# Kernel tuning notes

Measured on AMD Instinct MI355X. Metric: run time of the kernel, lower is better.

Reference implementation:

```python
import math
import jax, jax.numpy as jnp
from jax import lax
import numpy as np

D_MODEL = 1024
BATCH = 8
SEQ = 2048
DEPTH = 2

GRID_W = 64
CTX_LEN = 256
HEAD_DIM = 64
ROPE_FREQS_PER_AXIS = HEAD_DIM // 4
ROPE_BASE = 10000.0
EPS = 1e-6
FNET_GROUPS = 8
FNET_GROUP_DIM = 64
FNET_WIDTH = FNET_GROUPS * FNET_GROUP_DIM
RET_HEADS = 4
RET_QK_DIM = HEAD_DIM
RET_V_DIM = 2 * HEAD_DIM
RET_CHUNK = 128
DIFF_HEADS = 4
DIFF_QK_DIM = HEAD_DIM
DIFF_V_DIM = 2 * HEAD_DIM
Q_BLOCK = 128
N_BRANCHES = 3
N_EXPERTS = 16
EC_FACTOR = 2
EXPERT_HIDDEN = 2 * D_MODEL
N_MOD = 6
IN_WIDTHS = (FNET_WIDTH,
             RET_HEADS * RET_QK_DIM, RET_HEADS * RET_QK_DIM, RET_HEADS * RET_V_DIM, RET_HEADS * RET_V_DIM,
             DIFF_HEADS * 2 * DIFF_QK_DIM, DIFF_HEADS * 2 * DIFF_QK_DIM, DIFF_HEADS * DIFF_V_DIM,
             N_BRANCHES * D_MODEL)
IN_WIDTH = sum(IN_WIDTHS)
IN_SPLITS = tuple(int(s) for s in np.cumsum(IN_WIDTHS)[:-1])


def rms_norm(x, gain=None):
    xf = x.astype(jnp.float32)
    y = xf * lax.rsqrt(jnp.mean(xf * xf, axis=-1, keepdims=True) + EPS)
    if gain is not None:
        y = y * gain.astype(jnp.float32)
    return y.astype(x.dtype)


def head_layer_norm(o):
    mu = jnp.mean(o, axis=-1, keepdims=True)
    var = jnp.mean(jnp.square(o - mu), axis=-1, keepdims=True)
    return (o - mu) * lax.rsqrt(var + EPS)


def modulation(cvec, w_mod, b_mod):
    m = jax.nn.silu(cvec) @ w_mod + b_mod
    return jnp.split(m[..., None, :], N_MOD, axis=-1)


def adaln(h, shift, scale):
    return h * (1.0 + scale) + shift


def axial_rope(rows):
    row = jnp.repeat(jnp.arange(rows, dtype=jnp.float32), GRID_W)
    col = jnp.tile(jnp.arange(GRID_W, dtype=jnp.float32), rows)
    inv = ROPE_BASE ** (-jnp.arange(ROPE_FREQS_PER_AXIS, dtype=jnp.float32) / ROPE_FREQS_PER_AXIS)
    ang = jnp.concatenate([row[:, None] * inv, col[:, None] * inv], axis=-1)
    return jnp.cos(ang), jnp.sin(ang)


def apply_rope(x, cos, sin):
    shape = (cos.shape[0],) + (1,) * (x.ndim - 3) + (cos.shape[-1],)
    c = cos.reshape(shape).astype(x.dtype)
    s = sin.reshape(shape).astype(x.dtype)
    x1, x2 = jnp.split(x, 2, axis=-1)
    return jnp.concatenate([x1 * c - x2 * s, x2 * c + x1 * s], axis=-1)


def mixer_inputs(h, w_in, q_gain, k_gain, rope):
    B, N, _ = h.shape
    fo, rq, rk, rv, rg, dq, dk, dv, gates = jnp.split(h @ w_in, IN_SPLITS, axis=-1)
    rq = rq.reshape(B, N, RET_HEADS, RET_QK_DIM) * (RET_QK_DIM ** -0.5)
    rk = rk.reshape(B, N, RET_HEADS, RET_QK_DIM)
    rv = rv.reshape(B, N, RET_HEADS, RET_V_DIM)
    dq = rms_norm(dq.reshape(B, N, DIFF_HEADS, 2, DIFF_QK_DIM), q_gain)
    dk = rms_norm(dk.reshape(B, N, DIFF_HEADS, 2, DIFF_QK_DIM), k_gain)
    dv = dv.reshape(B, N, DIFF_HEADS, DIFF_V_DIM)
    if rope is not None:
        cos, sin = rope
        rq, rk = apply_rope(rq, cos, sin), apply_rope(rk, cos, sin)
        dq, dk = apply_rope(dq, cos, sin), apply_rope(dk, cos, sin)
    return fo, (rq, rk, rv, rg), (dq, dk, dv), gates


def fourier_mix(u):
    B, N, _ = u.shape
    g = u.reshape(B, N, FNET_GROUPS, FNET_GROUP_DIM).astype(jnp.float32)
    f = jnp.fft.fft2(g, axes=(1, 3), norm='ortho').real
    return f.reshape(B, N, FNET_WIDTH).astype(u.dtype)


def retention_scan(q, k, v, log_gamma, state0, include_diag):
    B, N, H, _ = q.shape
    dv = v.shape[-1]
    n_chunks = N // RET_CHUNK

    def to_chunks(t):
        return t.astype(jnp.float32).reshape(B, n_chunks, RET_CHUNK, H, t.shape[-1]).transpose(1, 0, 3, 2, 4)

    qc, kc, vc = to_chunks(q), to_chunks(k), to_chunks(v)
    lg = log_gamma.astype(jnp.float32)
    pos = jnp.arange(RET_CHUNK, dtype=jnp.float32)
    rel = pos[:, None] - pos[None, :]
    keep = (rel >= 0) if include_diag else (rel > 0)
    intra_decay = jnp.where(keep, jnp.exp(lg[:, None, None] * jnp.maximum(rel, 0.0)), 0.0)
    q_decay = jnp.exp(lg[:, None] * (pos + 1.0))[..., None]
    k_decay = jnp.exp(lg[:, None] * (RET_CHUNK - 1.0 - pos))[..., None]
    chunk_decay = jnp.exp(lg * RET_CHUNK)[:, None, None]

    def step(state, blk):
        qb, kb, vb = blk
        scores = jnp.einsum('bhid,bhjd->bhij', qb, kb) * intra_decay
        out = (jnp.einsum('bhij,bhje->bhie', scores, vb)
               + jnp.einsum('bhid,bhde->bhie', qb * q_decay, state))
        state = state * chunk_decay + jnp.einsum('bhjd,bhje->bhde', kb * k_decay, vb)
        return state, out

    state, out = lax.scan(step, state0.astype(jnp.float32), (qc, kc, vc))
    return out.transpose(1, 0, 3, 2, 4).reshape(B, N, H, dv), state


def bidirectional_retention(q, k, v, decays, state_f, state_b):
    out_f, s_f = retention_scan(q, k, v, decays[0], state_f, True)
    out_b, s_b = retention_scan(q[:, ::-1], k[:, ::-1], v[:, ::-1], decays[1], state_b, False)
    return out_f + out_b[:, ::-1], s_f, s_b


def retention_final_states(k, v, decays):
    N = k.shape[1]
    pos = jnp.arange(N, dtype=jnp.float32)
    lg = decays.astype(jnp.float32)
    w_f = jnp.exp(lg[0][None, :] * (N - 1.0 - pos)[:, None])
    w_b = jnp.exp(lg[1][None, :] * pos[:, None])
    kf, vf = k.astype(jnp.float32), v.astype(jnp.float32)
    s_f = jnp.einsum('nh,bnhd,bnhe->bhde', w_f, kf, vf)
    s_b = jnp.einsum('nh,bnhd,bnhe->bhde', w_b, kf, vf)
    return s_f, s_b


def retention_output(o, rg):
    B, N = o.shape[:2]
    return head_layer_norm(o).reshape(B, N, -1).astype(rg.dtype) * jax.nn.silu(rg)


def diff_attention_block(q, k, v, lam):
    s = jnp.einsum('bqhcd,bkhcd->bhcqk', q, k).astype(jnp.float32) * (DIFF_QK_DIM ** -0.5)
    p = jax.nn.softmax(s, axis=-1)
    a = p[:, :, 0] - lam * p[:, :, 1]
    return jnp.einsum('bhqk,bkhe->bqhe', a.astype(v.dtype), v)


def blockwise_diff_attention(q, k, v, lam):
    B, N = q.shape[:2]
    nq = N // Q_BLOCK
    qb = jnp.moveaxis(q.reshape((B, nq, Q_BLOCK) + q.shape[2:]), 1, 0)
    out = lax.map(lambda blk: diff_attention_block(blk, k, v, lam), qb)
    return jnp.moveaxis(out, 0, 1).reshape(B, N, DIFF_HEADS, DIFF_V_DIM)


def diff_output(o, lam_init):
    B, N = o.shape[:2]
    return (rms_norm(o) * (1.0 - lam_init)).reshape(B, N, -1)


def merge_branches(fo, ro, do, gate_logits, w_fo, w_ro, w_do, w_o):
    g_f, g_r, g_d = jnp.split(jax.nn.sigmoid(gate_logits), N_BRANCHES, axis=-1)
    return (g_f * (fo @ w_fo) + g_r * (ro @ w_ro) + g_d * (do @ w_do)) @ w_o


def expert_choice_moe(h, w_router, w_gate, w_up, w_down):
    B, N, D = h.shape
    cap = EC_FACTOR * N // N_EXPERTS
    aff = jax.nn.softmax((h @ w_router).astype(jnp.float32), axis=-1)
    top_w, top_idx = lax.top_k(jnp.swapaxes(aff, 1, 2), cap)
    xs = jax.vmap(lambda hb, ib: hb[ib])(h, top_idx)
    hid = jax.nn.silu(jnp.einsum('becd,edf->becf', xs, w_gate)) * jnp.einsum('becd,edf->becf', xs, w_up)
    ye = jnp.einsum('becf,efd->becd', hid, w_down) * top_w[..., None].astype(h.dtype)
    return jax.vmap(lambda ib, yb: jnp.zeros((N, D), yb.dtype).at[ib.reshape(-1)].add(yb.reshape(-1, D)))(top_idx, ye)


def setup_inputs(seed: int = 0) -> dict:
    key = jax.random.key(seed)
    ks = jax.random.split(key, 24)

    def normal(k, shape, scale):
        return jax.random.normal(k, shape, jnp.float32) * scale

    base_decay = jnp.asarray(np.log(1.0 - 2.0 ** (-5.0 - np.arange(RET_HEADS))), jnp.float32)
    mix_width = FNET_WIDTH
    return {
        'x': normal(ks[0], (BATCH, SEQ, D_MODEL), 1.0),
        'c': normal(ks[1], (BATCH, D_MODEL), 1.0),
        'ctx': normal(ks[2], (BATCH, CTX_LEN, D_MODEL), 1.0),
        'c_ctx': normal(ks[3], (D_MODEL,), 1.0),
        'w_mod': normal(ks[4], (DEPTH, D_MODEL, N_MOD * D_MODEL), 0.5 * D_MODEL ** -0.5),
        'b_mod': normal(ks[5], (DEPTH, N_MOD * D_MODEL), 0.02),
        'g_attn': 1.0 + normal(ks[6], (DEPTH, D_MODEL), 0.02),
        'g_ffn': 1.0 + normal(ks[7], (DEPTH, D_MODEL), 0.02),
        'w_in': normal(ks[8], (DEPTH, D_MODEL, IN_WIDTH), D_MODEL ** -0.5),
        'ret_decay': base_decay * (1.0 + normal(ks[9], (DEPTH, 2, RET_HEADS), 0.05)),
        'diff_qn': 1.0 + normal(ks[10], (DEPTH, DIFF_QK_DIM), 0.02),
        'diff_kn': 1.0 + normal(ks[11], (DEPTH, DIFF_QK_DIM), 0.02),
        'diff_lambda': normal(ks[12], (DEPTH, 4, DIFF_QK_DIM), 0.1),
        'w_fnet_o': normal(ks[13], (DEPTH, mix_width, D_MODEL), mix_width ** -0.5),
        'w_ret_o': normal(ks[14], (DEPTH, RET_HEADS * RET_V_DIM, D_MODEL), (RET_HEADS * RET_V_DIM) ** -0.5),
        'w_diff_o': normal(ks[15], (DEPTH, DIFF_HEADS * DIFF_V_DIM, D_MODEL), (DIFF_HEADS * DIFF_V_DIM) ** -0.5),
        'w_out': normal(ks[16], (DEPTH, D_MODEL, D_MODEL), D_MODEL ** -0.5),
        'w_router': normal(ks[17], (DEPTH, D_MODEL, N_EXPERTS), D_MODEL ** -0.5),
        'w_exp_gate': normal(ks[18], (DEPTH, N_EXPERTS, D_MODEL, EXPERT_HIDDEN), D_MODEL ** -0.5),
        'w_exp_up': normal(ks[19], (DEPTH, N_EXPERTS, D_MODEL, EXPERT_HIDDEN), D_MODEL ** -0.5),
        'w_exp_down': normal(ks[20], (DEPTH, N_EXPERTS, EXPERT_HIDDEN, D_MODEL), EXPERT_HIDDEN ** -0.5),
    }


def reference(x, c, ctx, c_ctx, w_mod, b_mod, g_attn, g_ffn, w_in, ret_decay, diff_qn, diff_kn, diff_lambda,
              w_fnet_o, w_ret_o, w_diff_o, w_out, w_router, w_exp_gate, w_exp_up, w_exp_down):
    B, N, _ = x.shape
    ROWS = N // GRID_W
    rope = axial_rope(ROWS)
    xc = ctx
    zero_state = jnp.zeros((B, RET_HEADS, RET_QK_DIM, RET_V_DIM), jnp.float32)
    for layer in range(DEPTH):
        last = layer == DEPTH - 1
        lam_init = 0.8 - 0.6 * math.exp(-0.3 * layer)
        lq1, lk1, lq2, lk2 = diff_lambda[layer].astype(jnp.float32)
        lam = jnp.exp(jnp.sum(lq1 * lk1)) - jnp.exp(jnp.sum(lq2 * lk2)) + lam_init
        mx = modulation(c, w_mod[layer], b_mod[layer])
        mc = modulation(c_ctx, w_mod[layer], b_mod[layer])
        decays = ret_decay[layer]
        branch_w = (w_fnet_o[layer], w_ret_o[layer], w_diff_o[layer], w_out[layer])
        moe_w = (w_router[layer], w_exp_gate[layer], w_exp_up[layer], w_exp_down[layer])

        hc = adaln(rms_norm(xc, g_attn[layer]), mc[0], mc[1])
        fc, (rqc, rkc, rvc, rgc), (dqc, dkc, dvc), gates_c = mixer_inputs(hc, w_in[layer], diff_qn[layer], diff_kn[layer], None)
        if last:
            s_f, s_b = retention_final_states(rkc, rvc, decays)
        else:
            ro_c, s_f, s_b = bidirectional_retention(rqc, rkc, rvc, decays, zero_state, zero_state)
            do_c = diff_attention_block(dqc, dkc, dvc, lam)
            mix_c = merge_branches(fourier_mix(fc), retention_output(ro_c, rgc), diff_output(do_c, lam_init), gates_c, *branch_w)
            xc_next = xc + mc[2] * mix_c
            h2c = adaln(rms_norm(xc_next, g_ffn[layer]), mc[3], mc[4])
            xc_next = xc_next + mc[5] * expert_choice_moe(h2c, *moe_w)

        h = adaln(rms_norm(x, g_attn[layer]), mx[0], mx[1])
# ... rest of the reference not shown
```

## Files before the change

kernel.hip:

```cpp
#include <hip/hip_runtime.h>
#include <cstdio>
#include <cstdint>

#ifndef PROBE_MASK
#define PROBE_MASK 0
#endif
#ifndef MK_MULTI_LAUNCH
#define MK_MULTI_LAUNCH 0
#endif

#define GAS __attribute__((address_space(1)))
#define LAS __attribute__((address_space(3)))
typedef unsigned short bf16;
typedef short bf16x8 __attribute__((ext_vector_type(8)));
typedef short s16x4 __attribute__((ext_vector_type(4)));
typedef float f32x4 __attribute__((ext_vector_type(4)));
typedef float f32x16 __attribute__((ext_vector_type(16)));
typedef unsigned u32x4 __attribute__((ext_vector_type(4)));
typedef unsigned u32x2 __attribute__((ext_vector_type(2)));
typedef float f32x2_t __attribute__((ext_vector_type(2)));
typedef __bf16 bf16x2_t __attribute__((ext_vector_type(2)));

constexpr int D = 1024, NB = 8, SEQ = 2048, CTX = 256, DEPTH = 2, GRIDW = 64;
constexpr int TC = NB * CTX, TL = NB * SEQ, TA = TC + TL;
// ... 488 lines not shown
struct EpiMerge {
    static constexpr bool PERM = true;
    const bf16* PROJ; bf16* MIXB; int row_off;
    __device__ __forceinline__ void operator()(Acc& acc, const Unit& u, int wr, int wc, int fr, int fq) const {
        const int row0 = row_off + u.pm * 256 + wr * 64 + fr, col0 = u.pn * 256 + wc * 32 + 8 * fq, seg = u.tag;
#pragma unroll
        for (int ai = 0; ai < 2; ++ai)
#pragma unroll
            for (int m = 0; m < 4; ++m) { const size_t row = (size_t)(row0 + ai * 128 + m * 16);
#pragma unroll
                for (int bj = 0; bj < 2; ++bj) { const int col = col0 + bj * 128;
                    const u32x4 ga = *(const u32x4*)(PROJ + row * NPROJ + C_GATE + seg * 1024 + col);
                    float f[8];
                    if (seg < 2) { const u32x4 gb = *(const u32x4*)(PROJ + row * NPROJ + C_GATE + (seg + 1) * 1024 + col);
#pragma unroll
                        for (int q = 0; q < 4; ++q) { f[2 * q] = bflo(ga[q]) * __builtin_amdgcn_rcpf(bflo(gb[q])); f[2 * q + 1] = bfhi(ga[q]) * __builtin_amdgcn_rcpf(bfhi(gb[q])); }
                    } else {
#pragma unroll
                        for (int q = 0; q < 4; ++q) { f[2 * q] = bflo(ga[q]); f[2 * q + 1] = bfhi(ga[q]); }
                    }
                    f32x4 v0 = acc[ai][bj][m][0], v1 = acc[ai][bj][m][1];
                    v0 = v0 * (f32x4){f[0], f[1], f[2], f[3]}; v1 = v1 * (f32x4){f[4], f[5], f[6], f[7]};
                    if (seg < 2) { acc[ai][bj][m][0] = v0; acc[ai][bj][m][1] = v1; }
                    else { u32x4 w; w.x = pk2(v0[0], v0[1]); w.y = pk2(v0[2], v0[3]); w.z = pk2(v1[0], v1[1]); w.w = pk2(v1[2], v1[3]);
                        *(u32x4*)(MIXB + row * D + col) = w; acc[ai][bj][m][0] = (f32x4){0.f, 0.f, 0.f, 0.f}; acc[ai][bj][m][1] = (f32x4){0.f, 0.f, 0.f, 0.f}; } }
                asm volatile("" ::: "memory"); }
    }
};
struct EpiOut {
    static constexpr bool PERM = false;
    const float* base_ctx; const float* base_lat; float* XR; const float* mod2; int row_off;
    __device__ __forceinline__ void operator()(Acc& acc, const Unit& u, int wr, int wc, int fr, int fq) const {
        const int row0 = row_off + u.pm * 256 + wr * 64 + fr, col0 = u.pn * 256 + wc * 32 + 4 * fq;
        const int v = vec_of_row(row_off + u.pm * 256);
        f32x4 mv[2][2];
#pragma unroll
        for (int bj = 0; bj < 2; ++bj)
#pragma unroll
            for (int n = 0; n < 2; ++n) mv[bj][n] = *(const f32x4*)(mod2 + (size_t)v * 6144 + col0 + bj * 128 + n * 16);
#pragma unroll
        for (int ai = 0; ai < 2; ++ai)
#pragma unroll
            for (int m = 0; m < 4; ++m) { const int row = row0 + ai * 128 + m * 16;
                const float* bp = row < TC ? base_ctx + (size_t)row * D : base_lat + (size_t)(row - TC) * D; float* op = XR + (size_t)row * D;
#pragma unroll
                for (int bj = 0; bj < 2; ++bj)
#pragma unroll
                    for (int n = 0; n < 2; ++n) { const int c = col0 + bj * 128 + n * 16; *(f32x4*)(op + c) = *(const f32x4*)(bp + c) + mv[bj][n] * acc[ai][bj][m][n]; } }
        pg8::zero_acc(acc);
    }
};
struct EpiGU {
    static constexpr bool PERM = true;
    bf16* HID;
    __device__ __forceinline__ void operator()(Acc& acc, const Unit& u, int wr, int wc, int fr, int fq) const {
        const int row0 = u.pm * 256 + wr * 64 + fr, col0 = u.pn * 128 + wc * 32 + 8 * fq;
#pragma unroll
        for (int ai = 0; ai < 2; ++ai)
#pragma unroll
            for (int m = 0; m < 4; ++m) { float h[8];
#pragma unroll
                for (int n = 0; n < 2; ++n)
#pragma unroll
                    for (int j = 0; j < 4; ++j) { const float g = acc[ai][0][m][n][j], up = acc[ai][1][m][n][j]; h[4 * n + j] = siluf_(g) * up; }
                u32x4 w; w.x = pk2(h[0], h[1]); w.y = pk2(h[2], h[3]); w.z = pk2(h[4], h[5]); w.w = pk2(h[6], h[7]);
                *(u32x4*)(HID + (size_t)(row0 + ai * 128 + m * 16) * EH + col0) = w; }
        pg8::zero_acc(acc);
    }
};
struct EpiDown {
    static constexpr bool PERM = true;
    bf16* YE; const float* topw;
    __device__ __forceinline__ void operator()(Acc& acc, const Unit& u, int wr, int wc, int fr, int fq) const {
        const int row0 = u.pm * 256 + wr * 64 + fr, col0 = u.pn * 256 + wc * 32 + 8 * fq;
#pragma unroll
        for (int ai = 0; ai < 2; ++ai)
#pragma unroll
            for (int m = 0; m < 4; ++m) { const int row = row0 + ai * 128 + m * 16; const float tw = topw[row];
#pragma unroll
                for (int bj = 0; bj < 2; ++bj) { const f32x4 v0 = acc[ai][bj][m][0] * tw, v1 = acc[ai][bj][m][1] * tw;
                    u32x4 w; w.x = pk2(v0[0], v0[1]); w.y = pk2(v0[2], v0[3]); w.z = pk2(v1[0], v1[1]); w.w = pk2(v1[2], v1[3]);
                    *(u32x4*)(YE + (size_t)row * D + col0 + bj * 128) = w; } }
        pg8::zero_acc(acc);
    }
};

struct SchedInproj {
    int G, c, ncc; const char* HB; const char* WT;
    __device__ __forceinline__ bool next(int i, Unit& u) const {
        const long L = (long)i * G + c; int pm, pn;
        if (L < 64 * 28) { pg8::grid_order(L, 64, 28, pm, pn); pm += 8; }
        else { if (!pg8::grid_order(L - 64 * 28, 8, ncc, pm, pn)) return false; if (ncc == 7) pn = pn < 3 ? pn + 1 : pn + 5; }
        const size_t tile = (size_t)256 * D * 2;
        if (pn < 24) { u.pm = pm; u.pn = pn; u.A = HB + pm * tile; u.B = WT + pn * tile; u.tag = (pn < 2 || (pn >= 6 && pn < 10)) ? 2 : (pn >= 12 ? 1 : 0); }
        else { u.pm = pn - 24; u.pn = pm; u.A = WT + (size_t)(24 + pn - 24) * tile; u.B = HB + pm * tile; u.tag = 3; }
        return true; }
};
struct EpiInproj {
    static constexpr bool PERM = true;
    bf16* PROJ; bf16* GT; bf16* GTC; const float* rc; const float* rs; const float* qn; const float* kn;
    __device__ __forceinline__ void operator()(Acc& acc, const Unit& u, int wr, int wc, int fr, int fq) const {
        if (u.tag == 3) { EpiGT E{GT, GTC}; E(acc, u, wr, wc, fr, fq); return; }
        if (u.tag < 2) { EpiBf16 E{PROJ, NPROJ, u.tag == 1 ? 0 : 1000}; E(acc, u, wr, wc, fr, fq); return; }
        const int tile = u.pn; const bool is_d = tile >= 6, is_q = (tile == 0 || tile == 6 || tile == 7);
        f32x4 g1[2], g2[2];
        if (is_d) { const float* G = is_q ? qn : kn;
#pragma unroll
            for (int n = 0; n < 2; ++n) { g1[n] = *(const f32x4*)(G + 8 * fq + 4 * n); g2[n] = *(const f32x4*)(G + 32 + 8 * fq + 4 * n); } }
        const int row0 = u.pm * 256 + wr * 64 + fr; const bool lat = u.pm >= 8;
#pragma unroll
        for (int ai = 0; ai < 2; ++ai)
#pragma unroll
            for (int m = 0; m < 4; ++m) { const int row = row0 + ai * 128 + m * 16;
                f32x4 x1[2] = {acc[ai][0][m][0], acc[ai][0][m][1]}, x2[2] = {acc[ai][1][m][0], acc[ai][1][m][1]};
                if (is_d) {
                    float ss = 0.f;
#pragma unroll
                    for (int n = 0; n < 2; ++n) ss += (x1[n][0] * x1[n][0] + x1[n][1] * x1[n][1]) + (x1[n][2] * x1[n][2] + x1[n][3] * x1[n][3]) + (x2[n][0] * x2[n][0] + x2[n][1] * x2[n][1]) + (x2[n][2] * x2[n][2] + x2[n][3] * x2[n][3]);
                    ss += __shfl_xor(ss, 16); ss += __shfl_xor(ss, 32);
                    const float rinv = __builtin_amdgcn_rsqf(ss * (1.0f / 64.0f) + EPS);
#pragma unroll
                    for (int n = 0; n < 2; ++n) { x1[n] = x1[n] * rinv * g1[n]; x2[n] = x2[n] * rinv * g2[n]; }
                } else if (tile == 0) {
#pragma unroll
                    for (int n = 0; n < 2; ++n) { x1[n] = x1[n] * 0.125f; x2[n] = x2[n] * 0.125f; }
                }
                f32x4 o1[2], o2[2];
                if (lat) { const int pos = (row - TC) & (SEQ - 1);
#pragma unroll
                    for (int n = 0; n < 2; ++n) { const f32x4 c = *(const f32x4*)(rc + pos * 32 + 8 * fq + 4 * n), sn = *(const f32x4*)(rs + pos * 32 + 8 * fq + 4 * n);
                        o1[n] = x1[n] * c - x2[n] * sn; o2[n] = x2[n] * c + x1[n] * sn; }
                } else { o1[0] = x1[0]; o1[1] = x1[1]; o2[0] = x2[0]; o2[1] = x2[1]; }
                if (is_d && is_q) { const float k = 0.125f * LOG2E;
#pragma unroll
                    for (int n = 0; n < 2; ++n) { o1[n] = o1[n] * k; o2[n] = o2[n] * k; } }
                bf16* dst = PROJ + (size_t)row * NPROJ + tile * 256 + 64 * wc + 8 * fq;
                u32x4 w; w.x = pk2(o1[0][0], o1[0][1]); w.y = pk2(o1[0][2], o1[0][3]); w.z = pk2(o1[1][0], o1[1][1]); w.w = pk2(o1[1][2], o1[1][3]); *(u32x4*)dst = w;
                w.x = pk2(o2[0][0], o2[0][1]); w.y = pk2(o2[0][2], o2[0][3]); w.z = pk2(o2[1][0], o2[1][1]); w.w = pk2(o2[1][2], o2[1][3]); *(u32x4*)(dst + 32) = w;
                asm volatile("" ::: "memory"); }
        pg8::zero_acc(acc);
    }
};
__device__ __forceinline__ void phase_inproj(Frame& F, int layer) {
    const float* rc = (const float*)(F.ws + WS_ROPE);
    SchedInproj S{F.G, (int)blockIdx.x, layer == DEPTH - 1 ? 7 : 28, (const char*)(F.ws + WS_HB), (const char*)(F.ws + WS_WIN + layer * WIN_L)};
    EpiInproj E{(bf16*)(F.ws + WS_PROJ), (bf16*)(F.ws + WS_GT), (bf16*)(F.ws + WS_GTC), rc, rc + SEQ * 32, inp(F, IN_QN) + layer * 64, inp(F, IN_KN) + layer * 64};
    pg8::gemm_phase(F.lds, F.tid, D, S, E);
}

namespace att {
constexpr int KPITCH = 144, VPITCH = 320, KC_BYTES = 64 * KPITCH, V_BYTES = 64 * VPITCH, BUF_BYTES = 2 * KC_BYTES + V_BYTES;
constexpr int SCR_OFF = 2 * BUF_BYTES;
constexpr int QW_OFF = SCR_OFF + 8 * 256;
__device__ __forceinline__ int crow(int r, int hi) { return (r & 3) + 8 * (r >> 2) + 4 * hi; }
__device__ __forceinline__ s16x4 vtr(const LAS unsigned char* p) { typedef short v4i16_t __attribute__((ext_vector_type(4))); return __builtin_bit_cast(s16x4, __builtin_amdgcn_ds_read_tr16_b64_v4i16((LAS v4i16_t*)p)); }

struct UnitDesc {
    int mode;
    int qrow0;
    int qpos0;
    int h;
    int krowA, ntA;
    int krowB, ntB;
    int kindB;
    int nseq;
    int outrow0;
    float lgf, lgb;
    float lam, scale_out;
};

__device__ __forceinline__ void unit(const Frame& F, const UnitDesc& u) {
    LAS unsigned char* lds = F.lds;
    const int tid = F.tid, lane = F.lane, wid = F.wave, r32 = lane & 31, hi = lane >> 5;
    const bf16* PROJ = (const bf16*)(F.ws + WS_PROJ);
    const bool diff = u.mode == 0;
    const int comp = diff ? (wid >> 2) : 0;
    const int qoff = diff ? 32 * (wid & 3) : 32 * wid;
    const int kcol = diff ? C_DK + u.h * 128 : C_RK + u.h * 64, vcol = diff ? C_DV + u.h * 128 : C_RV + u.h * 128;
    const int qcol = diff ? C_DQ + u.h * 128 + comp * 64 : C_RQ + u.h * 64;
    const int NT = u.ntA + u.ntB;
    bf16x8 qf[4];
    { const bf16* qp = PROJ + (size_t)(u.qrow0 + qoff + r32) * NPROJ + qcol + 8 * hi;
#pragma unroll
      for (int s = 0; s < 4; ++s) qf[s] = *(const bf16x8*)(qp + 16 * s); }
    f32x16 o[4];
#pragma unroll
    for (int d = 0; d < 4; ++d) o[d] = (f32x16){};
    float lsum = 0.f;
    u32x4 kreg[2], vreg[2];
    auto tile_row = [&](int t) { return t < u.ntA ? u.krowA + 64 * t : u.krowB + 64 * (t - u.ntA); };
    auto load_tile = [&](int t) {
        const int row0 = tile_row(t);
#pragma unroll
        for (int i = 0; i < 2; ++i) { const int cid = tid + 512 * i, key = cid >> 4, c16 = cid & 15;
            vreg[i] = *(const u32x4*)(PROJ + (size_t)(row0 + key) * NPROJ + vcol + c16 * 8);
            if (diff) kreg[i] = *(const u32x4*)(PROJ + (size_t)(row0 + key) * NPROJ + kcol + c16 * 8); }
        if (!diff) { const int key = tid >> 3, c8 = tid & 7; kreg[0] = *(const u32x4*)(PROJ + (size_t)(row0 + key) * NPROJ + kcol + c8 * 8); }
    };
    auto store_tile = [&](int buf) {
        LAS unsigned char* b = lds + buf * BUF_BYTES;
#pragma unroll
        for (int i = 0; i < 2; ++i) { const int cid = tid + 512 * i, key = cid >> 4, c16 = cid & 15;
            *(LAS u32x4*)(b + 2 * KC_BYTES + key * VPITCH + c16 * 16) = vreg[i];
            if (diff) *(LAS u32x4*)(b + (c16 >> 3) * KC_BYTES + key * KPITCH + (c16 & 7) * 16) = kreg[i]; }
        if (!diff) { const int key = tid >> 3, c8 = tid & 7; *(LAS u32x4*)(b + key * KPITCH + c8 * 16) = kreg[0]; }
    };
    load_tile(0); store_tile(0);
    __syncthreads();
    const int qpos = u.qpos0 + qoff + r32;
    for (int t = 0; t < NT; ++t) {
        if (t + 1 < NT) load_tile(t + 1);
        const LAS unsigned char* b = lds + (t & 1) * BUF_BYTES;
        const LAS unsigned char* kb = b + comp * KC_BYTES + r32 * KPITCH + hi * 16;
        u32x4 pw[4];
        const bool segB = t >= u.ntA; const int j0 = 64 * (segB ? t - u.ntA : t);
#pragma unroll
        for (int kh = 0; kh < 2; ++kh) {
            f32x16 sc = (f32x16){};
#pragma unroll
            for (int s = 0; s < 4; ++s) { const bf16x8 kf = *(const LAS bf16x8*)(kb + kh * 32 * KPITCH + s * 32); sc = __builtin_amdgcn_mfma_f32_32x32x16_bf16(kf, qf[s], sc, 0, 0, 0); }
            if (diff) {
#pragma unroll
                for (int r = 0; r < 16; ++r) sc[r] = __builtin_amdgcn_exp2f(sc[r]);
                float a = 0.f;
#pragma unroll
                for (int r = 0; r < 16; ++r) a += sc[r];
                lsum += a;
            } else if (!segB || u.kindB == 0) {
#pragma unroll
                for (int r = 0; r < 16; ++r) { const int d = qpos - (j0 + 32 * kh + crow(r, hi)); sc[r] *= __builtin_amdgcn_exp2f((float)d * (d >= 0 ? u.lgf : -u.lgb)); }
            } else {
#pragma unroll
                for (int r = 0; r < 16; ++r) { const int na = j0 + 32 * kh + crow(r, hi);
                    sc[r] *= __builtin_amdgcn_exp2f((float)(qpos + CTX - na) * u.lgf) + __builtin_amdgcn_exp2f((float)(u.nseq - qpos + na) * u.lgb); }
            }
            pw[2 * kh] = (u32x4){pk2(sc[0], sc[1]), pk2(sc[2], sc[3]), pk2(sc[4], sc[5]), pk2(sc[6], sc[7])};
            pw[2 * kh + 1] = (u32x4){pk2(sc[8], sc[9]), pk2(sc[10], sc[11]), pk2(sc[12], sc[13]), pk2(sc[14], sc[15])};
            __builtin_amdgcn_sched_barrier(0);
        }
        const LAS unsigned char* vb = b + 2 * KC_BYTES + (4 * hi + ((lane & 15) >> 2)) * VPITCH + ((lane >> 4) & 1) * 32 + (lane & 3) * 8;
        __builtin_amdgcn_sched_barrier(0);
#pragma unroll
        for (int dvb = 0; dvb < 4; ++dvb) {
#pragma unroll
            for (int ks = 0; ks < 4; ++ks) {
                const s16x4 lo = vtr(vb + ks * 16 * VPITCH + dvb * 64), hi4 = vtr(vb + ks * 16 * VPITCH + 8 * VPITCH + dvb * 64);
                const bf16x8 vf = (bf16x8){lo[0], lo[1], lo[2], lo[3], hi4[0], hi4[1], hi4[2], hi4[3]};
                o[dvb] = __builtin_amdgcn_mfma_f32_32x32x16_bf16(__builtin_bit_cast(bf16x8, pw[ks]), vf, o[dvb], 0, 0, 0);
            }
            __builtin_amdgcn_sched_barrier(0);
        }
        if (t + 1 < NT) store_tile((t + 1) & 1);
        __syncthreads();
    }
    LAS float* wsf = (LAS float*)(lds + SCR_OFF) + wid * 64;
    int lz = lane; asm volatile("" : "+v"(lz));
    const int r32e = lz & 31, hie = lz >> 5;
    if (diff) {
        lsum += __shfl_xor(lsum, 32);
        if (hie == 0) wsf[r32e] = __builtin_amdgcn_rcpf(lsum);
        LDS_WAIT();
        float rl[16];
#pragma unroll
        for (int r = 0; r < 16; ++r) rl[r] = wsf[crow(r, hie)];
        LAS float* XC = (LAS float*)lds;
        if (comp == 1) {
#pragma unroll
            for (int r = 0; r < 16; ++r) { const int q = qoff + crow(r, hie);
#pragma unroll
                for (int d = 0; d < 4; ++d) XC[q * 128 + 32 * d + r32e] = o[d][r] * rl[r] * u.lam; }
        }
        __syncthreads();
        if (comp == 0) {
            float ss[16];
#pragma unroll
            for (int r = 0; r < 16; ++r) { const int q = qoff + crow(r, hie); float a = 0.f;
#pragma unroll
                for (int d = 0; d < 4; ++d) { const float v = o[d][r] * rl[r] - XC[q * 128 + 32 * d + r32e]; o[d][r] = v; a += v * v; }
                ss[r] = a; }
#pragma unroll
            for (int r = 0; r < 16; ++r) { float a = ss[r]; a += __shfl_xor(a, 1); a += __shfl_xor(a, 2); a += __shfl_xor(a, 4); a += __shfl_xor(a, 8); a += __shfl_xor(a, 16);
                ss[r] = u.scale_out * __builtin_amdgcn_rsqf(a * (1.0f / 128.0f) + EPS); }
            bf16* DO = (bf16*)(F.ws + WS_FO + 2 * MIX_ONE);
#pragma unroll
            for (int r = 0; r < 16; ++r) { bf16* op = DO + (size_t)(u.outrow0 + qoff + crow(r, hie)) * 512 + u.h * 128 + r32e;
#pragma unroll
                for (int d = 0; d < 4; ++d) op[32 * d] = (bf16)f2bf(o[d][r] * ss[r]); }
        }
    } else {
        bf16* RO = (bf16*)(F.ws + WS_FO + 1 * MIX_ONE);
#pragma unroll
        for (int r = 0; r < 16; ++r) {
            float a = (o[0][r] + o[1][r]) + (o[2][r] + o[3][r]);
            a += __shfl_xor(a, 1); a += __shfl_xor(a, 2); a += __shfl_xor(a, 4); a += __shfl_xor(a, 8); a += __shfl_xor(a, 16);
            const float mu = a * (1.0f / 128.0f); float q = 0.f;
#pragma unroll
            for (int d = 0; d < 4; ++d) { const float v = o[d][r] - mu; o[d][r] = v; q += v * v; }
            q += __shfl_xor(q, 1); q += __shfl_xor(q, 2); q += __shfl_xor(q, 4); q += __shfl_xor(q, 8); q += __shfl_xor(q, 16);
            const float rstd = __builtin_amdgcn_rsqf(q * (1.0f / 128.0f) + EPS);
            const size_t row = (size_t)(u.outrow0 + qoff + crow(r, hie));
            const bf16* gp = PROJ + row * NPROJ + C_RG + u.h * 128 + r32e; bf16* op = RO + row * 512 + u.h * 128 + r32e;
#pragma unroll
            for (int d = 0; d < 4; ++d) { const float g = bf2f(gp[32 * d]); op[32 * d] = (bf16)f2bf(o[d][r] * rstd * siluf_(g)); }
        }
    }
    __syncthreads();
}
}

constexpr int NDFT_CU = 128;

__device__ __forceinline__ void phase_mixers(Frame& F, int layer, int rep) {
    const bool last = layer == DEPTH - 1;
#if !defined(ONLY_SUB) || ONLY_SUB == 1
    if ((int)blockIdx.x < NDFT_CU && F.G > NDFT_CU) {
        {
            SchedGrid S{SEQ / 256, 4096 / 256, NDFT_CU, (int)blockIdx.x, (const char*)(F.ws + WS_DFTL), (const char*)(F.ws + WS_GT), (size_t)256 * 4096 * 2, (size_t)256 * 4096 * 2, 0, 0};
            EpiDFT E{(bf16*)(F.ws + WS_FO), SEQ, TC};
            pg8::gemm_phase(F.lds, F.tid, 4096, S, E);
        }
        if (!last) {
            SchedGrid S{1, 4096 / 256, NDFT_CU, (int)blockIdx.x, (const char*)(F.ws + WS_DFTC), (const char*)(F.ws + WS_GTC), (size_t)256 * 512 * 2, (size_t)256 * 512 * 2, 0, 0};
            EpiDFT E{(bf16*)(F.ws + WS_FO), CTX, 0};
            pg8::gemm_phase(F.lds, F.tid, 512, S, E);
        }
    }
#endif
#if defined(ONLY_SUB) && ONLY_SUB == 1
    return;
#endif
    const int nunits = last ? 768 : 864;
    const float lam = lam_of(F, layer), so = 1.0f - lam_init_of(layer);
    unsigned* qctr = F.ctl + CW_QUEUE + 64 * (layer + 2 * rep);
    volatile LAS unsigned* qw = (volatile LAS unsigned*)(F.lds + att::QW_OFF);
    const bool solo = F.G <= NDFT_CU;
    (void)solo;
    for (;;) {
        if (F.tid == 0) *qw = __hip_atomic_fetch_add(qctr, 1u, RLX_AGENT);
        __syncthreads();
        const int i = (int)*qw;
        __syncthreads();
        if (i >= nunits) break;
        att::UnitDesc u{};
        u.lam = lam; u.scale_out = so;
        if (i < 512) { const int b = i >> 6, h = (i >> 4) & 3, qb = i & 15; u.mode = 0; u.h = h; u.qrow0 = TC + b * SEQ + qb * 128; u.qpos0 = qb * 128; u.krowA = TC + b * SEQ; u.ntA = 32; u.krowB = b * CTX; u.ntB = 4; }
        else if (i < 768) { const int j = i - 512, b = j >> 5, h = (j >> 3) & 3, qb = j & 7; u.mode = 1; u.h = h; u.qrow0 = TC + b * SEQ + qb * 256; u.qpos0 = qb * 256; u.krowA = TC + b * SEQ; u.ntA = 32; u.krowB = b * CTX; u.ntB = 4; u.kindB = 1; u.nseq = SEQ; }
        else if (i < 832) { const int j = i - 768, b = j >> 3, h = (j >> 1) & 3, qb = j & 1; u.mode = 0; u.h = h; u.qrow0 = b * CTX + qb * 128; u.qpos0 = qb * 128; u.krowA = b * CTX; u.ntA = 4; u.krowB = 0; u.ntB = 0; }
        else { const int j = i - 832, b = j >> 2, h = j & 3; u.mode = 1; u.h = h; u.qrow0 = b * CTX; u.qpos0 = 0; u.krowA = b * CTX; u.ntA = 4; u.krowB = 0; u.ntB = 0; u.kindB = 0; u.nseq = CTX; }
        u.outrow0 = u.qrow0;
        if (u.mode == 1) { u.lgf = inp(F, IN_RDEC)[(layer * 2 + 0) * 4 + u.h] * LOG2E; u.lgb = inp(F, IN_RDEC)[(layer * 2 + 1) * 4 + u.h] * LOG2E; }
        att::unit(F, u);
    }
}

__device__ __forceinline__ void phase_merge(Frame& F, int layer) {
    const int row_off = layer == DEPTH - 1 ? TC : 0, M = TA - row_off;
    SchedMerge S{M / 256, D / 256, F.G, (int)blockIdx.x, (const char*)(F.ws + WS_FO) + (size_t)row_off * 512 * 2, (const char*)(F.ws + WS_WFO + (size_t)layer * 3 * WMG_ONE), MIX_ONE, WMG_ONE, (size_t)256 * 512 * 2, (size_t)256 * 512 * 2};
    EpiMerge E{(const bf16*)(F.ws + WS_PROJ), (bf16*)(F.ws + WS_MIXB), row_off};
    pg8::gemm_phase(F.lds, F.tid, 512, S, E);
}
__device__ __forceinline__ void phase_outproj(Frame& F, int layer) {
    const int row_off = layer == DEPTH - 1 ? TC : 0, M = TA - row_off;
    SchedGrid S{M / 256, D / 256, F.G, (int)blockIdx.x, (const char*)(F.ws + WS_MIXB) + (size_t)row_off * D * 2, (const char*)(F.ws + WS_WOUT + layer * WOUT_L), (size_t)256 * D * 2, (size_t)256 * D * 2, 0, 0};
    const float* XR = (const float*)(F.ws + WS_XR);
    EpiOut E{layer == 0 ? inp(F, IN_CTX) : XR, layer == 0 ? inp(F, IN_X) : XR + (size_t)TC * D, (float*)(F.ws + WS_XR), (const float*)(F.ws + WS_MOD) + (size_t)layer * 9 * 6144 + 2 * 1024, row_off};
    pg8::gemm_phase(F.lds, F.tid, D, S, E);
}

__device__ __forceinline__ void phase_norm2(Frame& F, int layer) {
    const int gw = F.vcu * 8 + F.wave, NGW = F.G * 8, lane = F.lane, tid = F.tid;
    LAS float* wr_t = (LAS float*)F.lds;
    const float* wrt = inp(F, IN_WROUTER) + (size_t)layer * D * NE;
    for (int i = tid; i < D * NE; i += 512) { const int k = i >> 4, e = i & 15; wr_t[e * 1024 + k] = wrt[i]; }
    __syncthreads();
    const int r_lo = layer == DEPTH - 1 ? TC : 0;
    const float* XR = (const float*)(F.ws + WS_XR); bf16* HB = (bf16*)(F.ws + WS_HB); float* AFF = (float*)(F.ws + WS_AFF);
    for (int r = r_lo + gw; r < TA; r += NGW) {
        const int v = vec_of_row(r);
        f32x4 x[4];
#pragma unroll
        for (int j = 0; j < 4; ++j) x[j] = *(const f32x4*)(XR + (size_t)r * D + 4 * lane + 256 * j);
        float ss = 0.f;
#pragma unroll
        for (int j = 0; j < 4; ++j) ss += (x[j].x * x[j].x + x[j].y * x[j].y) + (x[j].z * x[j].z + x[j].w * x[j].w);
        const float rinv = __builtin_amdgcn_rsqf(wave_sum(ss) * (1.0f / D) + EPS);
        const float* g = inp(F, IN_GFFN) + (size_t)layer * D; const float* sh = mod_ptr(F, layer, v, 3); const float* scl = mod_ptr(F, layer, v, 4);
#pragma unroll
        for (int j = 0; j < 4; ++j) { const int k = 4 * lane + 256 * j; const f32x4 gv = *(const f32x4*)(g + k), sv = *(const f32x4*)(sh + k), cv = *(const f32x4*)(scl + k);
            x[j] = (x[j] * rinv * gv) * (cv + 1.0f) + sv;
            u32x2 w; w.x = pk2(x[j].x, x[j].y); w.y = pk2(x[j].z, x[j].w); *(u32x2*)(HB + (size_t)r * D + k) = w; }
        float mine = 0.f;
#pragma unroll
        for (int eg = 0; eg < 4; ++eg) {
            float a[4];
#pragma unroll
            for (int q = 0; q < 4; ++q) { float t = 0.f;
#pragma unroll
                for (int j = 0; j < 4; ++j) { const f32x4 w = *(const LAS f32x4*)(wr_t + (4 * eg + q) * 1024 + 4 * lane + 256 * j); t += (x[j].x * w.x + x[j].y * w.y) + (x[j].z * w.z + x[j].w * w.w); }
                a[q] = t; }
#pragma unroll
            for (int o = 1; o < 64; o <<= 1) {
#pragma unroll
                for (int q = 0; q < 4; ++q) a[q] += __shfl_xor(a[q], o); }
#pragma unroll
            for (int q = 0; q < 4; ++q) mine = (lane == 4 * eg + q) ? a[q] : mine;
            asm volatile("" ::: "memory");
        }
        float mx = mine;
        mx = fmaxf(mx, __shfl_xor(mx, 1)); mx = fmaxf(mx, __shfl_xor(mx, 2)); mx = fmaxf(mx, __shfl_xor(mx, 4)); mx = fmaxf(mx, __shfl_xor(mx, 8));
        const float ex = __expf(mine - mx); float den = ex;
        den += __shfl_xor(den, 1); den += __shfl_xor(den, 2); den += __shfl_xor(den, 4); den += __shfl_xor(den, 8);
        if (lane < 16) AFF[(size_t)r * 16 + lane] = ex * __builtin_amdgcn_rcpf(den);
    }
    __syncthreads();
}

__device__ __forceinline__ void phase_topk(Frame& F, int layer) {
    const bool last = layer == DEPTH - 1; const int tid = F.tid, lane = F.lane, wave = F.wave;
    const int RPE = last ? 2048 : 2304, lat_off = last ? 0 : 256;
    LAS unsigned* part = (LAS unsigned*)F.lds;
    LAS unsigned* cntG = part + 16;
    LAS unsigned* cntE = cntG + 32;
    LAS int* lst = (LAS int*)(cntE + 32);
    const float* AFF = (const float*)(F.ws + WS_AFF); int* INV = (int*)(F.ws + WS_INV); float* TOPW = (float*)(F.ws + WS_TOPW);
    const bf16* HB = (const bf16*)(F.ws + WS_HB); bf16* XS = (bf16*)(F.ws + WS_XS);
    const int nitems = last ? 128 : 256;
    for (int item = F.vcu; item < nitems; item += F.G) {
        int n, C, tokrow0, e, slot0;
        if (item < 128) { const int b = item >> 4; e = item & 15; n = SEQ; C = 256; tokrow0 = TC + b * SEQ; slot0 = e * RPE + lat_off + b * 256; }
        else { const int be = item - 128, b = be >> 4; e = be & 15; n = CTX; C = 32; tokrow0 = b * CTX; slot0 = e * RPE + b * 32; }
        float v[4]; unsigned key[4];
#pragma unroll
        for (int q = 0; q < 4; ++q) { const int i = tid + 512 * q; v[q] = i < n ? AFF[(size_t)(tokrow0 + i) * 16 + e] : 0.f; key[q] = __builtin_bit_cast(unsigned, v[q]); }
        unsigned t = 0u;
        for (int bit = 30; bit >= 0; --bit) {
            const unsigned cand = t | (1u << bit); unsigned c = 0u;
#pragma unroll
            for (int q = 0; q < 4; ++q) c += (unsigned)__builtin_popcountll(__ballot(key[q] >= cand));
            if (lane == 0) part[(bit & 1) * 8 + wave] = c;
            __syncthreads();
            unsigned tot = 0u;
#pragma unroll
            for (int w = 0; w < 8; ++w) tot += part[(bit & 1) * 8 + w];
            if (tot >= (unsigned)C) t = cand;
        }
        unsigned long long bg[4], be_[4];
#pragma unroll
        for (int q = 0; q < 4; ++q) { bg[q] = __ballot(key[q] > t); be_[q] = __ballot(key[q] == t && key[q] != 0u);
            if (lane == 0) { cntG[q * 8 + wave] = (unsigned)__builtin_popcountll(bg[q]); cntE[q * 8 + wave] = (unsigned)__builtin_popcountll(be_[q]); } }
        __syncthreads();
        unsigned totG = 0u, baseG[4] = {0u, 0u, 0u, 0u}, baseE[4] = {0u, 0u, 0u, 0u}; unsigned runG = 0u, runE = 0u;
#pragma unroll
        for (int q = 0; q < 4; ++q)
#pragma unroll
            for (int w = 0; w < 8; ++w) { const unsigned g = cntG[q * 8 + w], ee = cntE[q * 8 + w]; if (w == wave) { baseG[q] = runG; baseE[q] = runE; } runG += g; runE += ee; }
        totG = runG;
        const unsigned need = (unsigned)C - totG;
        const unsigned long long lt = (1ull << lane) - 1ull;
#pragma unroll
        for (int q = 0; q < 4; ++q) { const int i = tid + 512 * q;
            if (i < n) {
                const bool g = (bg[q] >> lane) & 1ull, eq = (be_[q] >> lane) & 1ull;
                const unsigned myG = baseG[q] + (unsigned)__builtin_popcountll(bg[q] & lt), myE = baseE[q] + (unsigned)__builtin_popcountll(be_[q] & lt);
                int sl = -1;
                if (g) sl = (int)myG; else if (eq && myE < need) sl = (int)(totG + myE);
                const int R = sl >= 0 ? slot0 + sl : -1;
                INV[(size_t)(tokrow0 + i) * 16 + e] = R;
                if (sl >= 0) { TOPW[R] = v[q]; lst[sl] = i; }
            } }
        __syncthreads();
        for (int sidx = wave; sidx < C; sidx += 8) { const int i = lst[sidx];
            const u32x4* src = (const u32x4*)(HB + (size_t)(tokrow0 + i) * D); u32x4* dst = (u32x4*)(XS + (size_t)(slot0 + sidx) * D);
            const u32x4 a = src[lane], bq = src[lane + 64]; dst[lane] = a; dst[lane + 64] = bq; }
        __syncthreads();
    }
}

__device__ __forceinline__ void phase_gateup(Frame& F, int layer) {
    const int RPE = layer == DEPTH - 1 ? 2048 : 2304;
    SchedGrid S{NE * RPE / 256, 4096 / 256, F.G, (int)blockIdx.x, (const char*)(F.ws + WS_XS), (const char*)(F.ws + WS_WGU), (size_t)256 * D * 2, (size_t)256 * D * 2, RPE / 256, WGU_E};
    EpiGU E{(bf16*)(F.ws + WS_HID)};
    pg8::gemm_phase(F.lds, F.tid, D, S, E);
}
__device__ __forceinline__ void phase_down(Frame& F, int layer) {
    const int RPE = layer == DEPTH - 1 ? 2048 : 2304;
    SchedGrid S{NE * RPE / 256, D / 256, F.G, (int)blockIdx.x, (const char*)(F.ws + WS_HID), (const char*)(F.ws + WS_WD), (size_t)256 * EH * 2, (size_t)256 * EH * 2, RPE / 256, WD_E};
    EpiDown E{(bf16*)(F.ws + WS_YE), (const float*)(F.ws + WS_TOPW)};
    pg8::gemm_phase(F.lds, F.tid, EH, S, E);
}

constexpr int NPHASE = 1 + 10 * DEPTH + 1;
__global__ void __launch_bounds__(512, 2) mk_fwd(Args args) {
    extern __shared__ __attribute__((aligned(16))) unsigned char lds_raw[];
    Frame F;
    F.lds = (LAS unsigned char*)lds_raw; F.MISC = (volatile LAS unsigned*)(F.lds + MISC_OFF);
    F.tid = threadIdx.x; F.lane = F.tid & 63; F.wave = __builtin_amdgcn_readfirstlane(F.tid >> 6);
    F.G = gridDim.x; { const int bx = blockIdx.x; F.vcu = (F.G % 8 == 0) ? (bx % 8) * (F.G / 8) + bx / 8 : bx; }
    F.ws = args.ws; F.ctl = (unsigned*)(args.ws + WS_CTL); F.out = args.out;
    for (int u = F.tid; u < (LDS_BYTES - LDSCTL_OFF) / 4; u += 512) ((LAS unsigned*)(F.lds + LDSCTL_OFF))[u] = 0u;
    __syncthreads();
    XcdBarrier bar; bar.bar = F.ctl + CW_BAR; bar.x = 0; bar.st = nullptr;
    const bool multi = (args.ph_hi - args.ph_lo) > 1;
    if (multi) bar = xcd_barrier_post(F.ctl + CW_BAR, F.MISC + 8);
    for (int ph = args.ph_lo; ph < args.ph_hi; ++ph) {
        const int layer = (ph - 1) / 10, k = (ph == 0) ? 10 : (ph == NPHASE - 1) ? 12 : (ph - 1) % 10;
        int reps = 1 + ((PROBE_MASK >> k) & 1);
        if (k == 0 && layer > 0 && (PROBE_MASK & 2048)) reps = 2;
        for (int rep = 0; rep < reps; ++rep) {
            { unsigned long long w = (unsigned long long)args.ws; asm volatile("" : "+s"(w)); F.ws = (unsigned char*)w; F.ctl = (unsigned*)(F.ws + WS_CTL); }
            { unsigned long long kp = (unsigned long long)__builtin_amdgcn_kernarg_segment_ptr(); asm volatile("" : "+s"(kp)); F.karg = (const void __attribute__((address_space(4)))*)kp; }
            { int l = (int)__builtin_amdgcn_mbcnt_hi(~0u, __builtin_amdgcn_mbcnt_lo(~0u, 0u)); asm volatile("" : "+v"(l)); F.lane = l; F.tid = F.wave * 64 + l; }
#ifdef ONLY_PHASE
            if (k != ONLY_PHASE) continue;
#endif
            switch (k) {
                case 10: phase_prologue(F); break;
                case 12: phase_norm(F, DEPTH); break;
                case 0: if (rep == 0) phase_norm(F, layer); if (layer > 0) convert_expert_weights(F, layer); break;
                case 1: phase_inproj(F, layer); break;
                case 2: break;
                case 3: phase_mixers(F, layer, rep); break;
                case 4: phase_merge(F, layer); break;
                case 5: if (rep == 0) phase_outproj(F, layer); break;
                case 6: phase_norm2(F, layer); break;
                case 7: phase_topk(F, layer); break;
                case 8: phase_gateup(F, layer); break;
                default: phase_down(F, layer); break;
            }
            if (rep + 1 < reps || ph + 1 < args.ph_hi) xcd_barrier(bar);
        }
    }
}

extern "C" void kernel_launch(void* const* d_in, const int* in_sizes, int n_in, void* d_out, int out_size, void* d_ws, size_t ws_size, hipStream_t stream) {
    static int grid = 0;
    if (grid == 0) {
        if (n_in != 21 || out_size != TL * D || ws_size < WS_END) { fprintf(stderr, "kernel_launch: unexpected shapes (n_in %d, out %d, ws %zu need %zu)\n", n_in, out_size, ws_size, (size_t)WS_END); grid = -1; return; }
        int dev = 0, cus = 0, per_cu = 0;
        if (hipGetDevice(&dev) != hipSuccess || hipDeviceGetAttribute(&cus, hipDeviceAttributeMultiprocessorCount, dev) != hipSuccess) { grid = -1; return; }
        if (hipFuncSetAttribute((const void*)mk_fwd, hipFuncAttributeMaxDynamicSharedMemorySize, LDS_BYTES) != hipSuccess) { fprintf(stderr, "kernel_launch: hipFuncSetAttribute failed\n"); grid = -1; return; }
        if (hipOccupancyMaxActiveBlocksPerMultiprocessor(&per_cu, (const void*)mk_fwd, 512, LDS_BYTES) != hipSuccess || per_cu < 1) { fprintf(stderr, "kernel_launch: occupancy query says %d\n", per_cu); per_cu = 1; }
        (void)hipGetLastError();
        grid = cus * (per_cu >= 1 ? 1 : 1);
        if (grid % 8 != 0 || grid <= NDFT_CU) fprintf(stderr, "kernel_launch: unusual grid %d\n", grid);
    }
    if (grid < 0) return;
    (void)hipMemsetAsync((char*)d_ws + WS_CTL, 0, CTL_BYTES, stream);
    Args a{};
    for (int i = 0; i < 21; ++i) a.in[i] = (const float*)d_in[i];
    a.out = (float*)d_out; a.ws = (unsigned char*)d_ws;
#if MK_MULTI_LAUNCH
    for (int ph = 0; ph < NPHASE; ++ph) { a.ph_lo = ph; a.ph_hi = ph + 1; hipLaunchKernelGGL(mk_fwd, dim3(grid), dim3(512), LDS_BYTES, stream, a); }
#else
    a.ph_lo = 0; a.ph_hi = NPHASE;
    void* kargs[] = {&a};
    hipError_t e = hipLaunchCooperativeKernel((const void*)mk_fwd, dim3(grid), dim3(512), kargs, LDS_BYTES, stream);
    if (e != hipSuccess) fprintf(stderr, "kernel_launch: cooperative launch failed: %s (grid %d)\n", hipGetErrorString(e), grid);
#endif
}
```

Before: 3.366 ms.

## Compute retention chunk states in a separate phase and reuse them for cross-chunk terms

Adds a phase in the previously empty slot that computes decay-weighted K^T V states per 256-token block and head, in both directions, and writes them to a workspace buffer. Latent retention units then combine these states with decay weights and apply them to the queries with MFMA, and attend only to their own block instead of scanning all 36 key tiles. This replaces quadratic-in-sequence work with a chunkwise-recurrent form. The cost is an extra phase with a grid barrier, fp32 state traffic, and bf16 rounding of the states.

```diff
diff --git a/kernel.hip b/kernel.hip
--- a/kernel.hip
+++ b/kernel.hip
@@ -664,6 +664,7 @@
 constexpr int KPITCH = 144, VPITCH = 320, KC_BYTES = 64 * KPITCH, V_BYTES = 64 * VPITCH, BUF_BYTES = 2 * KC_BYTES + V_BYTES;
 constexpr int SCR_OFF = 2 * BUF_BYTES;
 constexpr int QW_OFF = SCR_OFF + 8 * 256;
+constexpr int S_OFF = 81920, S_BYTES = 128 * KPITCH;
 __device__ __forceinline__ int crow(int r, int hi) { return (r & 3) + 8 * (r >> 2) + 4 * hi; }
 __device__ __forceinline__ s16x4 vtr(const LAS unsigned char* p) { typedef short v4i16_t __attribute__((ext_vector_type(4))); return __builtin_bit_cast(s16x4, __builtin_amdgcn_ds_read_tr16_b64_v4i16((LAS v4i16_t*)p)); }
 
@@ -679,6 +680,7 @@
     int outrow0;
     float lgf, lgb;
     float lam, scale_out;
+    int cross, bh, blk;
 };
 
 __device__ __forceinline__ void unit(const Frame& F, const UnitDesc& u) {
@@ -699,6 +701,43 @@
 #pragma unroll
     for (int d = 0; d < 4; ++d) o[d] = (f32x16){};
     float lsum = 0.f;
+    if (!diff && u.cross) {
+        const float* LB = (const float*)(F.ws + WS_LBUF) + (size_t)u.bh * 9 * 2 * 64 * 128;
+        const int dv = tid & 127, dg = tid >> 7, c = u.blk;
+        float sf[16], sb[16];
+#pragma unroll
+        for (int k = 0; k < 16; ++k) { sf[k] = 0.f; sb[k] = 0.f; }
+        for (int bp = 0; bp < 9; ++bp) {
+            const float wf = bp == 8 ? __builtin_amdgcn_exp2f(u.lgf * 256.f * (float)c) : (bp < c ? __builtin_amdgcn_exp2f(u.lgf * 256.f * (float)(c - 1 - bp)) : 0.f);
+            const float wb = bp == 8 ? __builtin_amdgcn_exp2f(u.lgb * 256.f * (float)(7 - c)) : (bp > c ? __builtin_amdgcn_exp2f(u.lgb * 256.f * (float)(bp - c - 1)) : 0.f);
+            const float* Lf = LB + (size_t)(bp * 2 + 0) * 64 * 128 + (16 * dg) * 128 + dv; const float* Lb = Lf + 64 * 128;
+            if (wf != 0.f) {
+#pragma unroll
+                for (int k = 0; k < 16; ++k) sf[k] += wf * Lf[k * 128]; }
+            if (wb != 0.f) {
+#pragma unroll
+                for (int k = 0; k < 16; ++k) sb[k] += wb * Lb[k * 128]; }
+        }
+        LAS unsigned char* sp = lds + S_OFF + dv * KPITCH + dg * 32;
+        *(LAS u32x4*)(sp) = (u32x4){pk2(sf[0], sf[1]), pk2(sf[2], sf[3]), pk2(sf[4], sf[5]), pk2(sf[6], sf[7])};
+        *(LAS u32x4*)(sp + 16) = (u32x4){pk2(sf[8], sf[9]), pk2(sf[10], sf[11]), pk2(sf[12], sf[13]), pk2(sf[14], sf[15])};
+        *(LAS u32x4*)(sp + S_BYTES) = (u32x4){pk2(sb[0], sb[1]), pk2(sb[2], sb[3]), pk2(sb[4], sb[5]), pk2(sb[6], sb[7])};
+        *(LAS u32x4*)(sp + S_BYTES + 16) = (u32x4){pk2(sb[8], sb[9]), pk2(sb[10], sb[11]), pk2(sb[12], sb[13]), pk2(sb[14], sb[15])};
+        __syncthreads();
+        const int p = qoff + r32; const float ai = __builtin_amdgcn_exp2f(u.lgf * (float)(p + 1)), bi = __builtin_amdgcn_exp2f(u.lgb * (float)(256 - p));
+#pragma unroll
+        for (int s4 = 0; s4 < 4; ++s4) {
+            const u32x4 qw = __builtin_bit_cast(u32x4, qf[s4]); u32x4 qa, qb;
+#pragma unroll
+            for (int q = 0; q < 4; ++q) { const float lo = bflo(qw[q]), hh = bfhi(qw[q]); qa[q] = pk2(lo * ai, hh * ai); qb[q] = pk2(lo * bi, hh * bi); }
+#pragma unroll
+            for (int d = 0; d < 4; ++d) {
+                const LAS unsigned char* bp = lds + S_OFF + (32 * d + r32) * KPITCH + (16 * s4 + 8 * hi) * 2;
+                o[d] = __builtin_amdgcn_mfma_f32_32x32x16_bf16(__builtin_bit_cast(bf16x8, qa), *(const LAS bf16x8*)bp, o[d], 0, 0, 0);
+                o[d] = __builtin_amdgcn_mfma_f32_32x32x16_bf16(__builtin_bit_cast(bf16x8, qb), *(const LAS bf16x8*)(bp + S_BYTES), o[d], 0, 0, 0);
+            }
+        }
+    }
     u32x4 kreg[2], vreg[2];
     auto tile_row = [&](int t) { return t < u.ntA ? u.krowA + 64 * t : u.krowB + 64 * (t - u.ntA); };
     auto load_tile = [&](int t) {
@@ -820,6 +859,52 @@
 }
 }
 
+namespace rst {
+constexpr int KP = 192, VP = 320, KB_BYTES = 128 * KP, VB_BYTES = 128 * VP;
+__device__ __forceinline__ void unit(const Frame& F, int layer, int b, int h, int blk) {
+    LAS unsigned char* lds = F.lds; const int tid = F.tid, lane = F.lane, wid = F.wave, hi = lane >> 5;
+    const bf16* PROJ = (const bf16*)(F.ws + WS_PROJ);
+    const int row0 = blk < 8 ? TC + b * SEQ + blk * 256 : b * CTX;
+    const float lgf = inp(F, IN_RDEC)[(layer * 2 + 0) * 4 + h] * LOG2E, lgb = inp(F, IN_RDEC)[(layer * 2 + 1) * 4 + h] * LOG2E;
+    const int dir = wid >> 2, dvb = wid & 3;
+    f32x16 acc0 = (f32x16){}, acc1 = (f32x16){};
+    for (int half = 0; half < 2; ++half) {
+#pragma unroll
+        for (int i = 0; i < 2; ++i) { const int cid = tid + 512 * i, tok = cid >> 3, c8 = cid & 7, p = half * 128 + tok;
+            const u32x4 kv = *(const u32x4*)(PROJ + (size_t)(row0 + p) * NPROJ + C_RK + h * 64 + c8 * 8);
+            const float wf = __builtin_amdgcn_exp2f((float)(255 - p) * lgf), wb = __builtin_amdgcn_exp2f((float)p * lgb);
+            u32x4 kf, kb;
+#pragma unroll
+            for (int q = 0; q < 4; ++q) { const float lo = bflo(kv[q]), hh = bfhi(kv[q]); kf[q] = pk2(lo * wf, hh * wf); kb[q] = pk2(lo * wb, hh * wb); }
+            *(LAS u32x4*)(lds + tok * KP + c8 * 16) = kf; *(LAS u32x4*)(lds + KB_BYTES + tok * KP + c8 * 16) = kb; }
+#pragma unroll
+        for (int i = 0; i < 4; ++i) { const int cid = tid + 512 * i, tok = cid >> 4, c16 = cid & 15, p = half * 128 + tok;
+            *(LAS u32x4*)(lds + 2 * KB_BYTES + tok * VP + c16 * 16) = *(const u32x4*)(PROJ + (size_t)(row0 + p) * NPROJ + C_RV + h * 128 + c16 * 8); }
+        __syncthreads();
+        const LAS unsigned char* ka = lds + dir * KB_BYTES + (8 * hi + ((lane & 15) >> 2)) * KP + ((lane >> 4) & 1) * 32 + (lane & 3) * 8;
+        const LAS unsigned char* va = lds + 2 * KB_BYTES + (8 * hi + ((lane & 15) >> 2)) * VP + dvb * 64 + ((lane >> 4) & 1) * 32 + (lane & 3) * 8;
+#pragma unroll
+        for (int ks = 0; ks < 8; ++ks) {
+            const s16x4 v0 = att::vtr(va + ks * 16 * VP), v1 = att::vtr(va + ks * 16 * VP + 4 * VP);
+            const bf16x8 vf = (bf16x8){v0[0], v0[1], v0[2], v0[3], v1[0], v1[1], v1[2], v1[3]};
+            const s16x4 a0 = att::vtr(ka + ks * 16 * KP), a1 = att::vtr(ka + ks * 16 * KP + 4 * KP);
+            const s16x4 b0 = att::vtr(ka + ks * 16 * KP + 64), b1 = att::vtr(ka + ks * 16 * KP + 4 * KP + 64);
+            acc0 = __builtin_amdgcn_mfma_f32_32x32x16_bf16((bf16x8){a0[0], a0[1], a0[2], a0[3], a1[0], a1[1], a1[2], a1[3]}, vf, acc0, 0, 0, 0);
+            acc1 = __builtin_amdgcn_mfma_f32_32x32x16_bf16((bf16x8){b0[0], b0[1], b0[2], b0[3], b1[0], b1[1], b1[2], b1[3]}, vf, acc1, 0, 0, 0);
+        }
+        __syncthreads();
+    }
+    float* L = (float*)(F.ws + WS_LBUF) + ((size_t)((b * 4 + h) * 9 + blk) * 2 + dir) * 64 * 128;
+    const int r32 = lane & 31;
+#pragma unroll
+    for (int r = 0; r < 16; ++r) { const int d = att::crow(r, hi); L[(size_t)d * 128 + 32 * dvb + r32] = acc0[r]; L[(size_t)(32 + d) * 128 + 32 * dvb + r32] = acc1[r]; }
+}
+}
+__device__ __forceinline__ void phase_retstate(Frame& F, int layer) {
+    for (int i = F.vcu; i < 288; i += F.G) { const int blk = i % 9, bh = i / 9; rst::unit(F, layer, bh >> 2, bh & 3, blk); }
+}
+
+
 constexpr int NDFT_CU = 128;
 
 __device__ __forceinline__ void phase_mixers(Frame& F, int layer, int rep) {
@@ -856,7 +941,7 @@
         att::UnitDesc u{};
         u.lam = lam; u.scale_out = so;
         if (i < 512) { const int b = i >> 6, h = (i >> 4) & 3, qb = i & 15; u.mode = 0; u.h = h; u.qrow0 = TC + b * SEQ + qb * 128; u.qpos0 = qb * 128; u.krowA = TC + b * SEQ; u.ntA = 32; u.krowB = b * CTX; u.ntB = 4; }
-        else if (i < 768) { const int j = i - 512, b = j >> 5, h = (j >> 3) & 3, qb = j & 7; u.mode = 1; u.h = h; u.qrow0 = TC + b * SEQ + qb * 256; u.qpos0 = qb * 256; u.krowA = TC + b * SEQ; u.ntA = 32; u.krowB = b * CTX; u.ntB = 4; u.kindB = 1; u.nseq = SEQ; }
+        else if (i < 768) { const int j = i - 512, b = j >> 5, h = (j >> 3) & 3, qb = j & 7; u.mode = 1; u.h = h; u.qrow0 = TC + b * SEQ + qb * 256; u.qpos0 = 0; u.krowA = u.qrow0; u.ntA = 4; u.krowB = 0; u.ntB = 0; u.kindB = 0; u.nseq = SEQ; u.cross = 1; u.bh = b * 4 + h; u.blk = qb; }
         else if (i < 832) { const int j = i - 768, b = j >> 3, h = (j >> 1) & 3, qb = j & 1; u.mode = 0; u.h = h; u.qrow0 = b * CTX + qb * 128; u.qpos0 = qb * 128; u.krowA = b * CTX; u.ntA = 4; u.krowB = 0; u.ntB = 0; }
         else { const int j = i - 832, b = j >> 2, h = j & 3; u.mode = 1; u.h = h; u.qrow0 = b * CTX; u.qpos0 = 0; u.krowA = b * CTX; u.ntA = 4; u.krowB = 0; u.ntB = 0; u.kindB = 0; u.nseq = CTX; }
         u.outrow0 = u.qrow0;
@@ -1030,7 +1115,7 @@
                 case 12: phase_norm(F, DEPTH); break;
                 case 0: if (rep == 0) phase_norm(F, layer); if (layer > 0) convert_expert_weights(F, layer); break;
                 case 1: phase_inproj(F, layer); break;
-                case 2: break;
+                case 2: phase_retstate(F, layer); break;
                 case 3: phase_mixers(F, layer, rep); break;
                 case 4: phase_merge(F, layer); break;
                 case 5: if (rep == 0) phase_outproj(F, layer); break;
```

New measurement: 3.220 ms. 4.3% less time.
